# Optimization experiments

Hardware: AMD Instinct MI355X
Metric: run time of the kernel (lower is better)

## Reference

```python
import math
import jax, jax.numpy as jnp
from jax import lax

D_MODEL = 1024
BATCH = 32
SEQ = 2048
DEPTH = 4

HEAD_DIM = 64
QBLOCK = 128
A_HEADS = 8
A_KV = 2
A_WINDOW = 128
B_HEADS = 8
B_KV = 2
CMP_BLOCK = 32
CMP_STRIDE = 16
CMP_HIDDEN = 128
SEL_BLOCK = 64
SEL_TOPN = 16
B_WINDOW = 512
SEL_QCHUNK = 16
C_HEADS = 8
BRANCH_WIDTH = 512
N_BRANCH = 3
REL_BUCKETS = 32
REL_MAX_DIST = 128
D_FF = 2816
FFN_RES = 0.5
N_SUB = 3
EPS = 1e-6
IN_WIDTH = (A_HEADS + 2 * A_KV) * HEAD_DIM + (B_HEADS + 6 * B_KV) * HEAD_DIM + 3 * B_HEADS + 3 * C_HEADS * HEAD_DIM + N_BRANCH * D_MODEL


def in_layout():
    widths = [
        ("a_q", A_HEADS * HEAD_DIM), ("a_k", A_KV * HEAD_DIM), ("a_v", A_KV * HEAD_DIM),
        ("b_q", B_HEADS * HEAD_DIM),
        ("b_k_cmp", B_KV * HEAD_DIM), ("b_v_cmp", B_KV * HEAD_DIM),
        ("b_k_slc", B_KV * HEAD_DIM), ("b_v_slc", B_KV * HEAD_DIM),
        ("b_k_win", B_KV * HEAD_DIM), ("b_v_win", B_KV * HEAD_DIM),
        ("b_gate", 3 * B_HEADS),
        ("c_q", C_HEADS * HEAD_DIM), ("c_k", C_HEADS * HEAD_DIM), ("c_v", C_HEADS * HEAD_DIM),
        ("merge_gate", N_BRANCH * D_MODEL),
    ]
    out, off = {}, 0
    for name, w in widths:
        out[name] = (off, off + w)
        off += w
    return out


def rms_norm(x, gain):
    x32 = x.astype(jnp.float32)
    y = x32 * lax.rsqrt(jnp.mean(x32 * x32, axis=-1, keepdims=True) + EPS)
    return (y * gain.astype(jnp.float32)).astype(x.dtype)


def swiglu(h, w_gate, w_up, w_down):
    return (jax.nn.silu(h @ w_gate) * (h @ w_up)) @ w_down


def t5_bucket(dist):
    max_exact = REL_BUCKETS // 2
    d = jnp.maximum(dist, 0)
    ratio = jnp.log(jnp.maximum(d, 1).astype(jnp.float32) / max_exact) / math.log(REL_MAX_DIST / max_exact)
    large = jnp.minimum(max_exact + (ratio * (REL_BUCKETS - max_exact)).astype(jnp.int32), REL_BUCKETS - 1)
    return jnp.where(d < max_exact, d, large)


def masked_softmax(logits, mask):
    logits = jnp.where(mask, logits.astype(jnp.float32), -1e30)
    m = jnp.max(logits, axis=-1, keepdims=True)
    e = jnp.where(mask, jnp.exp(logits - m), 0.0)
    s = jnp.sum(e, axis=-1, keepdims=True)
    return e / jnp.where(s > 0, s, 1.0)


def band_bias(table, window):
    dist = window + jnp.arange(QBLOCK)[:, None] - jnp.arange(window + QBLOCK)[None, :]
    return jnp.moveaxis(table[t5_bucket(dist)], -1, 0).astype(jnp.float32)


def banded_attention(q, k, v, bias, window, sink):
    bsz, g, hpg, s, dh = q.shape
    nblk = s // QBLOCK
    span = window + QBLOCK
    kp = jnp.pad(k, ((0, 0), (0, 0), (window, 0), (0, 0)))
    vp = jnp.pad(v, ((0, 0), (0, 0), (window, 0), (0, 0)))
    qb = jnp.moveaxis(q.reshape(bsz, g, hpg, nblk, QBLOCK, dh), 3, 0)
    iq = jnp.arange(QBLOCK)[:, None]
    jk = jnp.arange(span)[None, :]
    dist = window + iq - jk
    in_band = (dist >= 0) & (dist < window)
    scale = 1.0 / math.sqrt(dh)

    def block(args):
        qi, blk = args
        start = blk * QBLOCK
        kb = lax.dynamic_slice_in_dim(kp, start, span, axis=2)
        vb = lax.dynamic_slice_in_dim(vp, start, span, axis=2)
        mask = in_band & (start - window + jk >= 0)
        logits = jnp.einsum('bghqd,bgkd->bghqk', qi, kb).astype(jnp.float32) * scale + bias
        logits = jnp.where(mask, logits, -1e30)
        if sink is None:
            p = jax.nn.softmax(logits, axis=-1)
        else:
            sk = sink.astype(jnp.float32)[None, :, :, None, None]
            m = jnp.maximum(jnp.max(logits, axis=-1, keepdims=True), sk)
            e = jnp.exp(logits - m)
            p = e / (jnp.sum(e, axis=-1, keepdims=True) + jnp.exp(sk - m))
        return jnp.einsum('bghqk,bgkd->bghqd', p.astype(vb.dtype), vb)

    out = lax.map(block, (qb, jnp.arange(nblk)))
    return jnp.moveaxis(out, 0, 3).reshape(bsz, g, hpg, s, dh)


def swa_sink_attention(q, k, v, sinks, rel_table_a):
    bsz, s, _ = q.shape
    hpg = A_HEADS // A_KV
    qh = q.reshape(bsz, s, A_KV, hpg, HEAD_DIM).transpose(0, 2, 3, 1, 4)
    kh = k.reshape(bsz, s, A_KV, HEAD_DIM).transpose(0, 2, 1, 3)
    vh = v.reshape(bsz, s, A_KV, HEAD_DIM).transpose(0, 2, 1, 3)
    bias = band_bias(rel_table_a, A_WINDOW).reshape(A_KV, hpg, QBLOCK, A_WINDOW + QBLOCK)
    o = banded_attention(qh, kh, vh, bias, A_WINDOW, sinks.reshape(A_KV, hpg))
    return o.transpose(0, 3, 1, 2, 4).reshape(bsz, s, A_HEADS * HEAD_DIM)


def nsa_compress(kv, pos, w1, w2):
    bsz, s, _ = kv.shape
    ncmp = (s - CMP_BLOCK) // CMP_STRIDE + 1
    kv_r = kv.reshape(bsz, s, B_KV, HEAD_DIM)
    idx = jnp.arange(ncmp)[:, None] * CMP_STRIDE + jnp.arange(CMP_BLOCK)[None, :]
    blocks = kv_r[:, idx] + pos[None, None, :, None, :]
    flat = blocks.transpose(0, 3, 1, 2, 4).reshape(bsz, B_KV, ncmp, CMP_BLOCK * HEAD_DIM)
    return jax.nn.gelu(flat @ w1) @ w2


def nsa_selected_attention(qh, k_slc, v_slc, sel_idx, rel_table_b):
    bsz, g, hpg, s, dh = qh.shape
    nsel = s // SEL_BLOCK
    n_top = sel_idx.shape[-1]
    nk = n_top * SEL_BLOCK
    nchunk = s // SEL_QCHUNK
    kb = k_slc.reshape(bsz, nsel, SEL_BLOCK, g, dh).transpose(0, 3, 1, 2, 4)
    vb = v_slc.reshape(bsz, nsel, SEL_BLOCK, g, dh).transpose(0, 3, 1, 2, 4)
    qc = jnp.moveaxis(qh.reshape(bsz, g, hpg, nchunk, SEL_QCHUNK, dh), 3, 0)
    ic = jnp.moveaxis(sel_idx.reshape(bsz, g, nchunk, SEL_QCHUNK, n_top), 2, 0)
    tc = jnp.arange(s).reshape(nchunk, SEL_QCHUNK)
    table = rel_table_b.reshape(REL_BUCKETS, g, hpg).transpose(1, 0, 2)
    gidx = jnp.arange(g)[None, :, None, None]
    gather = jax.vmap(jax.vmap(lambda blocks, ix: blocks[ix]))
    scale = 1.0 / math.sqrt(dh)

    def chunk(args):
        qi, ii, ti = args
        kg = gather(kb, ii).reshape(bsz, g, SEL_QCHUNK, nk, dh)
        vg = gather(vb, ii).reshape(bsz, g, SEL_QCHUNK, nk, dh)
        kpos = (ii[..., None] * SEL_BLOCK + jnp.arange(SEL_BLOCK)).reshape(bsz, g, SEL_QCHUNK, nk)
        dist = ti[None, None, :, None] - kpos
        bias = jnp.moveaxis(table[gidx, t5_bucket(dist)], -1, 2)
        logits = jnp.einsum('bghqd,bgqkd->bghqk', qi, kg).astype(jnp.float32) * scale + bias
        p = masked_softmax(logits, (dist >= 0)[:, :, None])
        return jnp.einsum('bghqk,bgqkd->bghqd', p.astype(vg.dtype), vg)

    out = lax.map(chunk, (qc, ic, tc))
    return jnp.moveaxis(out, 0, 3).reshape(bsz, g, hpg, s, dh)


def nsa_attention(q, k_cmp, v_cmp, k_slc, v_slc, k_win, v_win, gate_logits, cmp_pos, cmp_w1, cmp_w2, rel_table_b):
    bsz, s, _ = q.shape
    g, hpg = B_KV, B_HEADS // B_KV
    qh = q.reshape(bsz, s, g, hpg, HEAD_DIM).transpose(0, 2, 3, 1, 4)
    t = jnp.arange(s)
    scale = 1.0 / math.sqrt(HEAD_DIM)
    kc = nsa_compress(k_cmp, cmp_pos[0], cmp_w1[0], cmp_w2[0])
    vc = nsa_compress(v_cmp, cmp_pos[1], cmp_w1[1], cmp_w2[1])
    ncmp = kc.shape[2]
    cstart = jnp.arange(ncmp) * CMP_STRIDE
    cmp_mask = (cstart + CMP_BLOCK - 1)[None, :] <= t[:, None]
    logits_c = jnp.einsum('bghsd,bgnd->bghsn', qh, kc).astype(jnp.float32) * scale
    p_cmp = masked_softmax(logits_c, cmp_mask)
    o_cmp = jnp.einsum('bghsn,bgnd->bghsd', p_cmp.astype(vc.dtype), vc)
    nsel = s // SEL_BLOCK
    sstart = jnp.arange(nsel) * SEL_BLOCK
    overlap = ((cstart[:, None] < sstart[None, :] + SEL_BLOCK) & (cstart[:, None] + CMP_BLOCK > sstart[None, :])).astype(jnp.float32)
    imp = jnp.einsum('bgsn,nj->bgsj', jnp.sum(p_cmp, axis=2), overlap)
    cur = t // SEL_BLOCK
    jsel = jnp.arange(nsel)[None, :]
    forced = (jsel == 0) | (jsel == cur[:, None]) | (jsel == cur[:, None] - 1)
    future = sstart[None, :] > t[:, None]
    prio = jnp.where(forced, jnp.inf, jnp.where(future, -jnp.inf, imp))
    _, sel_idx = lax.top_k(prio, min(SEL_TOPN, nsel))
    o_slc = nsa_selected_attention(qh, k_slc, v_slc, sel_idx, rel_table_b)
    kw = k_win.reshape(bsz, s, g, HEAD_DIM).transpose(0, 2, 1, 3)
    vw = v_win.reshape(bsz, s, g, HEAD_DIM).transpose(0, 2, 1, 3)
    bias_w = band_bias(rel_table_b, B_WINDOW).reshape(g, hpg, QBLOCK, B_WINDOW + QBLOCK)
    o_win = banded_attention(qh, kw, vw, bias_w, B_WINDOW, None)
    gates = jax.nn.sigmoid(gate_logits.astype(jnp.float32)).reshape(bsz, s, 3, g, hpg).transpose(2, 0, 3, 4, 1)[..., None]
    gates = gates.astype(q.dtype)
    o = gates[0] * o_cmp + gates[1] * o_slc + gates[2] * o_win
    return o.transpose(0, 3, 1, 2, 4).reshape(bsz, s, B_HEADS * HEAD_DIM)


def stick_breaking_attention(q, k, v):
    bsz, s, _ = q.shape
    qh = q.reshape(bsz, s, C_HEADS, HEAD_DIM).transpose(0, 2, 1, 3)
    kh = k.reshape(bsz, s, C_HEADS, HEAD_DIM).transpose(0, 2, 1, 3)
    vh = v.reshape(bsz, s, C_HEADS, HEAD_DIM).transpose(0, 2, 1, 3)
    scale = 1.0 / math.sqrt(HEAD_DIM)
    outs = []
    for blk in range(s // QBLOCK):
        s0, s1 = blk * QBLOCK, (blk + 1) * QBLOCK
        z = jnp.einsum('bhqd,bhkd->bhqk', qh[:, :, s0:s1], kh[:, :, :s1]).astype(jnp.float32) * scale
        strict = jnp.arange(s1)[None, :] < jnp.arange(s0, s1)[:, None]
        log_keep = jnp.where(strict, jax.nn.log_sigmoid(-z), 0.0)
        later = lax.cumsum(log_keep, axis=3, reverse=True) - log_keep
        w = jnp.where(strict, jnp.exp(jax.nn.log_sigmoid(z) + later), 0.0)
        outs.append(jnp.einsum('bhqk,bhkd->bhqd', w.astype(vh.dtype), vh[:, :, :s1]))
    o = jnp.concatenate(outs, axis=2)
    return o.transpose(0, 2, 1, 3).reshape(bsz, s, C_HEADS * HEAD_DIM)


def token_mixing(u, w_in, sinks, cmp_pos, cmp_w1, cmp_w2, w_branch, w_out, rel_bias):
    lay = in_layout()

    def proj(name):
        a, b = lay[name]
        return u @ w_in[:, a:b]

    y_a = swa_sink_attention(proj("a_q"), proj("a_k"), proj("a_v"), sinks, rel_bias[:, :A_HEADS])
    y_b = nsa_attention(proj("b_q"), proj("b_k_cmp"), proj("b_v_cmp"), proj("b_k_slc"), proj("b_v_slc"),
                        proj("b_k_win"), proj("b_v_win"), proj("b_gate"), cmp_pos, cmp_w1, cmp_w2,
                        rel_bias[:, A_HEADS:A_HEADS + B_HEADS])
    y_c = stick_breaking_attention(proj("c_q"), proj("c_k"), proj("c_v"))
    bsz, s, _ = u.shape
    gates = jax.nn.sigmoid(proj("merge_gate")).reshape(bsz, s, N_BRANCH, D_MODEL)
    merged = (gates[:, :, 0] * (y_a @ w_branch[0]) + gates[:, :, 1] * (y_b @ w_branch[1])
              + gates[:, :, 2] * (y_c @ w_branch[2]))
    return merged @ w_out


# ... rest of the reference not shown
```

## Files before the change

### kernel.hip

```cpp
#include <hip/hip_runtime.h>
#include <hip/hip_cooperative_groups.h>
#include <cstdio>
#include <cstdint>
namespace cg = cooperative_groups;

#ifndef MK_PER_PHASE_LAUNCH
#define MK_PER_PHASE_LAUNCH 0
#endif

#ifndef PHMASK
#define PHMASK 0xFFFF
#endif
#define PHON(k) ((PHMASK >> (k)) & 1)
#ifndef REPMASK
#define REPMASK 0
#endif
#define NREP(k) (1 + ((REPMASK >> (k)) & 1))
#define LAS __attribute__((address_space(3)))
typedef unsigned short bf16_t;
typedef short bf16x8 __attribute__((ext_vector_type(8)));
typedef float f32x4 __attribute__((ext_vector_type(4)));
typedef float f32x2 __attribute__((ext_vector_type(2)));
typedef unsigned u32x4 __attribute__((ext_vector_type(4)));
typedef unsigned u32x2 __attribute__((ext_vector_type(2)));
// ... 182 lines not shown
    PG8_STAGE(PG8_SB(1, 0), cB + kstep, voffB); PG8_STAGE(PG8_SA(1, 0), cA + kstep, voffA); PG8_STAGE(PG8_SB(1, 1), cB + hstep + kstep, voffB);
    PG8_WAIT_V(6); PG8_BAR;
    for (;;) {
        const bool has_next = S.next(ui + 1, nxt);
        const char* nA = has_next ? nxt.A : cA; const char* nB = has_next ? nxt.B : cB;
        const int nt = cur.nt;
        for (int t = 0; t < nt; t += 2) {
            const bool last = (t == nt - 2);
            const char* a1 = cA + (size_t)(t + 1) * kstep;
            const char* a2 = last ? nA : cA + (size_t)(t + 2) * kstep; const char* b2 = last ? nB : cB + (size_t)(t + 2) * kstep;
            const char* a3 = a2 + kstep; const char* b3 = b2 + kstep;
            PG8_LDB(B0, 0, 0); PG8_LDB(B1, 0, 1); PG8_SCHED; PG8_LDA(At, 0, 0); PG8_STAGE(PG8_SA(1, 1), a1 + hstep, voffA);
            PG8_WAIT_V(8); PG8_WAIT_L(0); PG8_BAR; PG8_MMA(0, 0, At, B0); PG8_MMA(0, 1, At, B1); PG8_BAR; PG8_SCHED;
            PG8_LDA(At, 0, 1); PG8_STAGE(PG8_SB(0, 0), b2, voffB); PG8_STAGE(PG8_SB(0, 1), b2 + hstep, voffB); PG8_STAGE(PG8_SA(0, 0), a2, voffA);
            PG8_WAIT_V(8); PG8_WAIT_L(0); PG8_BAR; PG8_MMA(1, 0, At, B0); PG8_MMA(1, 1, At, B1); PG8_BAR; PG8_SCHED;
            PG8_LDB(B0, 1, 0); PG8_LDB(B1, 1, 1); PG8_SCHED; PG8_LDA(At, 1, 0); PG8_STAGE(PG8_SA(0, 1), a2 + hstep, voffA);
            PG8_WAIT_V(8); PG8_WAIT_L(0); PG8_BAR; PG8_MMA(0, 0, At, B0); PG8_MMA(0, 1, At, B1); PG8_BAR; PG8_SCHED;
            PG8_LDA(At, 1, 1); PG8_STAGE(PG8_SB(1, 0), b3, voffB); PG8_STAGE(PG8_SB(1, 1), b3 + hstep, voffB); PG8_STAGE(PG8_SA(1, 0), a3, voffA);
            PG8_WAIT_V(8); PG8_WAIT_L(0); PG8_BAR; PG8_MMA(1, 0, At, B0); PG8_MMA(1, 1, At, B1); PG8_BAR; PG8_SCHED;
        }
        if (wr == 0) PG8_BAR;
        E(acc, cur, wr, wc, fr, fq);
        if (!has_next) break;
#pragma unroll
        for (int a = 0; a < 2; ++a)
#pragma unroll
            for (int b = 0; b < 2; ++b)
#pragma unroll
                for (int m = 0; m < 4; ++m)
#pragma unroll
                    for (int n = 0; n < 2; ++n) acc[a][b][m][n] = (f32x4){0.f, 0.f, 0.f, 0.f};
        cur = nxt; cA = nA; cB = nB; ++ui;
        if (wr == 1) PG8_BAR;
    }
    PG8_WAIT_V(0);
    PG8_BAR;
#undef PG8_SA
#undef PG8_SB
#undef PG8_STAGE
#undef PG8_LDA
#undef PG8_LDB
#undef PG8_MMA
#undef PG8_WAIT_V
#undef PG8_WAIT_L
#undef PG8_BAR
#undef PG8_SCHED
}
}

struct Args {
    const float* in[17]; float* out; unsigned char* ws; int ph_lo, ph_hi;
};

__device__ __forceinline__ void phase_mods(LAS unsigned char* lds, const float* c, const float* ada_w, const float* ada_b, float* mods) {
    LAS float* sc = (LAS float*)lds;
    int tid_ = threadIdx.x; asm volatile("" : "+v"(tid_)); const int tid = tid_;
    for (int e = tid; e < 32 * 1024; e += 512) { const int b = e >> 10, k = e & 1023; const float v = c[e]; sc[k * 32 + b] = v * sigmoidf_(v); }
    __syncthreads();
    constexpr int NCOLT = DEPTH * 9216;
    for (int it = blockIdx.x; it < NCOLT / 512; it += (gridDim.x > 144 ? 72 : gridDim.x)) {
        const int n = it * 512 + tid, l = n / 9216, col = n % 9216;
        const float* w = ada_w + (size_t)l * 1024 * 9216 + col;
        float acc[32];
#pragma unroll
        for (int b = 0; b < 32; ++b) acc[b] = 0.f;
#pragma unroll 4
        for (int k = 0; k < 1024; ++k) { const float wv = w[(size_t)k * 9216];
#pragma unroll
            for (int q = 0; q < 8; ++q) { const f32x4 cv = *(const LAS f32x4*)(sc + k * 32 + q * 4); acc[q * 4 + 0] += wv * cv.x; acc[q * 4 + 1] += wv * cv.y; acc[q * 4 + 2] += wv * cv.z; acc[q * 4 + 3] += wv * cv.w; } }
        const float bb = ada_b[l * 9216 + col];
#pragma unroll
        for (int b = 0; b < 32; ++b) mods[((size_t)l * 32 + b) * 9216 + col] = acc[b] + bb;
    }
    __syncthreads();
}

__device__ __forceinline__ int wmap(int mode, int n) {
    if (mode == 0) return n;
    if (mode == 1) return ((n >> 2) << 3) + (n & 3);
    if (mode == 2) return ((n >> 2) << 3) + 4 + (n & 3);
    if (n < 2048) return n;
    if (n < 2072) return C_BG + (n - 2048);
    if (n < 3608) return n - 24;
    return NIN + (n - 3608);
}
__device__ __forceinline__ void tr_item(const float* W, int K, int N, bf16_t* WT, int mode, LAS float* scr, int item, int lane, int ldT = 0) {
    if (ldT == 0) ldT = K;
    const int nblk = (N + 31) / 32, kb = item / nblk, nb = item % nblk, k0 = 64 * kb, n0 = 32 * nb;
    const int qn = n0 + 4 * (lane & 7); const bool ok = qn < N;
#pragma unroll
    for (int i = 0; i < 8; ++i) { const int kk = 8 * i + (lane >> 3); const f32x4 v = ok ? *(const f32x4*)(W + (size_t)(k0 + kk) * N + qn) : (f32x4){0.f, 0.f, 0.f, 0.f};
        LAS float* d = scr + kk * 33 + 4 * (lane & 7); d[0] = v.x; d[1] = v.y; d[2] = v.z; d[3] = v.w; }
    asm volatile("s_waitcnt lgkmcnt(0)" ::: "memory");
    const int c = lane & 7;
#pragma unroll
    for (int j = 0; j < 4; ++j) { const int n = (lane >> 3) + 8 * j; const LAS float* s = scr + (8 * c) * 33 + n;
        u32x4 o; o.x = cvtpk(s[0 * 33], s[1 * 33]); o.y = cvtpk(s[2 * 33], s[3 * 33]); o.z = cvtpk(s[4 * 33], s[5 * 33]); o.w = cvtpk(s[6 * 33], s[7 * 33]);
        if (n0 + n < N) *(u32x4*)(WT + (size_t)wmap(mode, n0 + n) * ldT + k0 + 8 * c) = o; }
    asm volatile("s_waitcnt lgkmcnt(0)" ::: "memory");
}
__device__ __forceinline__ void phase_conv(LAS unsigned char* lds, const Args& a, int l, int wg0, int nwg) {
    int tid_ = threadIdx.x; asm volatile("" : "+v"(tid_));
    const int lane = tid_ & 63, wid = __builtin_amdgcn_readfirstlane(tid_ >> 6), gw = ((int)blockIdx.x - wg0) * 8 + wid, NGW = nwg * 8;
    LAS float* scr = (LAS float*)(lds + wid * 8704);
    bf16_t* Wb = (bf16_t*)(a.ws + WS_W);
    const float* wg = a.in[7] + (size_t)l * 2 * DM * FF; const float* wu = a.in[8] + (size_t)l * 2 * DM * FF; const float* wd = a.in[9] + (size_t)l * 2 * FF * DM;
    const float* win = a.in[10] + (size_t)l * DM * INW; const float* w1 = a.in[13] + (size_t)l * 2 * 2048 * 128; const float* w2 = a.in[14] + (size_t)l * 2 * 128 * 64;
    const float* wb = a.in[15] + (size_t)l * 3 * 512 * DM; const float* wo = a.in[16] + (size_t)l * DM * DM;
    constexpr int I_G = (DM / 64) * (FF / 32), I_D = (FF / 64) * (DM / 32), I_IN = (DM / 64) * ((INW + 31) / 32), I_B = (512 / 64) * (DM / 32), I_O = (DM / 64) * (DM / 32),
                  I_1 = (2048 / 64) * (128 / 32), I_2 = (128 / 64) * (64 / 32);
    constexpr int NITEMS = 4 * I_G + 2 * I_D + I_IN + 3 * I_B + I_O + 2 * I_1 + 2 * I_2;
    for (int it = gw; it < NITEMS; it += NGW) {
        int r = it;
        if (r < 4 * I_G) { const int j = r / (2 * I_G), gu = (r / I_G) & 1; tr_item((gu ? wu : wg) + (size_t)j * DM * FF, DM, FF, Wb + W_GU + (size_t)j * 5632 * DM, 1 + gu, scr, r % I_G, lane); continue; } r -= 4 * I_G;
        if (r < 2 * I_D) { const int j = r / I_D; tr_item(wd + (size_t)j * FF * DM, FF, DM, Wb + W_D + (size_t)j * DM * FF, 0, scr, r % I_D, lane); continue; } r -= 2 * I_D;
        if (r < I_IN) { tr_item(win, DM, INW, Wb + W_IN, 3, scr, r, lane); continue; } r -= I_IN;
        if (r < 3 * I_B) { const int j = r / I_B; tr_item(wb + (size_t)j * 512 * DM, 512, DM, (bf16_t*)(a.ws + WS_WB) + (size_t)j * DM * 1024, 0, scr, r % I_B, lane, 1024); continue; } r -= 3 * I_B;
        if (r < I_O) { tr_item(wo, DM, DM, Wb + W_O, 0, scr, r, lane); continue; } r -= I_O;
        if (r < 2 * I_1) { const int j = r / I_1; tr_item(w1 + (size_t)j * 2048 * 128, 2048, 128, Wb + W_1 + (size_t)j * 128 * 2048, 0, scr, r % I_1, lane); continue; } r -= 2 * I_1;
        { const int j = r / I_2; tr_item(w2 + (size_t)j * 128 * 64, 128, 64, Wb + W_2 + (size_t)j * 64 * 128, 0, scr, r % I_2, lane); }
    }
    { const int tot = (NIN - QP) * DM / 8; for (int e = gw * 64 + lane; e < tot; e += NGW * 64) *(u32x4*)(Wb + W_IN + (size_t)QP * DM + (size_t)e * 8) = (u32x4){0u, 0u, 0u, 0u}; }
    { const float* pos = a.in[12] + (size_t)l * 2 * 2048; float* hb = (float*)(a.ws + WS_HB);
      for (int o = gw; o < 256; o += NGW) { const int ty = o >> 7, hid = o & 127; float s = 0.f;
          for (int k = lane; k < 2048; k += 64) s += pos[ty * 2048 + k] * w1[((size_t)ty * 2048 + k) * 128 + hid];
// ... 190 lines not shown
                float mx = -1e30f;
#pragma unroll
                for (int nt = 0; nt < 4; ++nt)
#pragma unroll
                    for (int j = 0; j < 4; ++j) { const int dist = dbase - (16 * nt + j); const bool valid = (unsigned)dist < (unsigned)W;
                        const unsigned di = (unsigned)dist < 127u ? (unsigned)dist : 127u;
                        const float lg = valid ? (s[qt][nt][j] * C1 + lut[di]) : -1e30f; s[qt][nt][j] = lg; mx = fmaxf(mx, lg); }
                mx = fmaxf(mx, __shfl_xor(mx, 16)); mx = fmaxf(mx, __shfl_xor(mx, 32));
                mnew = fmaxf(mrun[qt], mx); alpha = __builtin_amdgcn_exp2f(mrun[qt] - mnew);
#pragma unroll
                for (int nt = 0; nt < 4; ++nt)
#pragma unroll
                    for (int j = 0; j < 4; ++j) s[qt][nt][j] = __builtin_amdgcn_exp2f(s[qt][nt][j] - mnew);
            }
            float ps = 0.f;
#pragma unroll
            for (int nt = 0; nt < 4; ++nt) ps += (s[qt][nt][0] + s[qt][nt][1]) + (s[qt][nt][2] + s[qt][nt][3]);
            lrun[qt] = lrun[qt] * alpha + ps;
            if (__any(mnew > mrun[qt])) {
#pragma unroll
                for (int dt = 0; dt < 4; ++dt) o[qt][dt] = o[qt][dt] * alpha; }
            mrun[qt] = mnew;
        }
        bf16x8 pb[2][2];
#pragma unroll
        for (int qt = 0; qt < 2; ++qt)
#pragma unroll
            for (int p = 0; p < 2; ++p) { u32x4 w; w.x = cvtpk(s[qt][2 * p][0], s[qt][2 * p][1]); w.y = cvtpk(s[qt][2 * p][2], s[qt][2 * p][3]);
                w.z = cvtpk(s[qt][2 * p + 1][0], s[qt][2 * p + 1][1]); w.w = cvtpk(s[qt][2 * p + 1][2], s[qt][2 * p + 1][3]); pb[qt][p] = __builtin_bit_cast(bf16x8, w); }
#pragma unroll
        for (int dt = 0; dt < 4; ++dt)
#pragma unroll
            for (int p = 0; p < 2; ++p) {
#pragma unroll
                for (int qt = 0; qt < 2; ++qt) o[qt][dt] = MFMA16(vfr[dt][p], pb[qt][p], o[qt][dt]); }
        }
        LDS_BARRIER();
        kb = kbn; kbn = kbnn; buf ^= 1;
    }
#pragma unroll
    for (int qt = 0; qt < 2; ++qt) { float l = lrun[qt]; l += __shfl_xor(l, 16); l += __shfl_xor(l, 32);
        const float inv = 1.f / l;
#pragma unroll
        for (int dt = 0; dt < 4; ++dt) o[qt][dt] = o[qt][dt] * inv; }
}

constexpr int AW_VT = 0, AW_LUT = 8 * ATT_TILE;
template <int MODE>
__device__ __forceinline__ void attn_wave(LAS unsigned char* lds, const bf16_t* qkv, bf16_t* Yout, const float* sinks, int wi) {
    int tid_ = threadIdx.x; asm volatile("" : "+v"(tid_));
    const int lane = tid_ & 63, wid = __builtin_amdgcn_readfirstlane(tid_ >> 6), c = lane & 15, g = lane >> 4;
    constexpr float LOG2E = 1.4426950408889634f, C1 = 0.125f * LOG2E;
    constexpr int NQT = 4;
    const int qb = (MODE == MODE_A) ? (wi & 127) : (wi & 31), h = (MODE == MODE_A) ? ((wi >> 7) & 1) * 4 : ((wi >> 5) & 7), b = wi >> 8;
    const int q0 = (MODE == MODE_A) ? qb * 16 : qb * 64;
    constexpr int QSTEP = (MODE == MODE_A) ? 0 : 16, HSTEP = (MODE == MODE_A) ? 1 : 0;
    const bf16_t* base = qkv + (size_t)b * SEQ * QP;
    const bf16_t* qp = base + (MODE == MODE_A ? C_AQ + h * 64 : C_CQ + h * 64);
    const bf16_t* kp = base + (MODE == MODE_A ? C_AK + (h >> 2) * 64 : C_CK + h * 64);
    const bf16_t* vp = base + (MODE == MODE_A ? C_AV + (h >> 2) * 64 : C_CV + h * 64);
    LAS unsigned char* Vs = lds + AW_VT + wid * ATT_TILE;
    const LAS float* lutp = (const LAS float*)(lds + AW_LUT) + h * 128;
    bf16x8 qf[NQT][2];
#pragma unroll
    for (int qt = 0; qt < NQT; ++qt)
#pragma unroll
        for (int ks = 0; ks < 2; ++ks) qf[qt][ks] = *(const bf16x8*)(qp + (size_t)(q0 + qt * QSTEP + c) * QP + qt * HSTEP * 64 + ks * 32 + g * 8);
    f32x4 o[NQT][4];
#pragma unroll
    for (int qt = 0; qt < NQT; ++qt)
#pragma unroll
        for (int dt = 0; dt < 4; ++dt) o[qt][dt] = (f32x4){0.f, 0.f, 0.f, 0.f};
    float mrun[NQT], lrun[NQT], carry[NQT];
#pragma unroll
    for (int qt = 0; qt < NQT; ++qt) { mrun[qt] = -1e30f; lrun[qt] = 0.f; carry[qt] = 0.f; }
    const int kb_hi = (MODE == MODE_A) ? ((q0 + 15) >> 5) : ((q0 + 63) >> 5);
    int kb_lo = 0;
    if (MODE == MODE_A) { const int lo = q0 - 127; kb_lo = lo > 0 ? (lo >> 5) : 0; }
    for (int kb = kb_hi; kb >= kb_lo; --kb) {
        const int k0 = kb * 32;
        u32x4 vr[4];
#pragma unroll
        for (int i = 0; i < 4; ++i) { const int e = lane + 64 * i; vr[i] = *(const u32x4*)(vp + (size_t)(k0 + (e >> 3)) * QP + (e & 7) * 8); }
        bf16x8 kf[2][2];
#pragma unroll
        for (int nt = 0; nt < 2; ++nt)
#pragma unroll
            for (int ks = 0; ks < 2; ++ks) kf[nt][ks] = *(const bf16x8*)(kp + (size_t)(k0 + 16 * nt + c) * QP + ks * 32 + g * 8);
#pragma unroll
        for (int i = 0; i < 4; ++i) { const int e = lane + 64 * i; *(LAS u32x4*)(Vs + (e >> 3) * KPB + (e & 7) * 16) = vr[i]; }
        bf16x8 vfr[4];
        { const LAS unsigned char* vb = Vs + (4 * g + (c >> 2)) * KPB + (c & 3) * 8;
#pragma unroll
          for (int dt = 0; dt < 4; ++dt) vfr[dt] = vfrag(vb + dt * 32); }
        __builtin_amdgcn_sched_barrier(0);
#pragma unroll
        for (int qt = 0; qt < NQT; ++qt) {
            bool live = (k0 <= q0 + QSTEP * qt + 15);
            if (MODE == MODE_A) live = live && (q0 + QSTEP * qt - (k0 + 31) < 128);
            if (MODE == MODE_C) { const bool dq = __all(carry[qt] < -150.1f); live = live && !dq; }
            if (!live) continue;
            f32x4 s[2];
#pragma unroll
            for (int nt = 0; nt < 2; ++nt) { f32x4 z = (f32x4){0.f, 0.f, 0.f, 0.f}; z = MFMA16(kf[nt][0], qf[qt][0], z); s[nt] = MFMA16(kf[nt][1], qf[qt][1], z); }
            const int dbase = q0 + QSTEP * qt + c - k0 - 4 * g;
            if (MODE == MODE_A) {
                float mx = -1e30f;
#pragma unroll
                for (int nt = 0; nt < 2; ++nt)
#pragma unroll
                    for (int j = 0; j < 4; ++j) { const int dist = dbase - (16 * nt + j); const bool valid = (unsigned)dist < 128u;
                        const float bias2 = lutp[qt * HSTEP * 128 + (dist & 127)];
                        const float lg = valid ? (s[nt][j] * C1 + bias2) : -1e30f; s[nt][j] = lg; mx = fmaxf(mx, lg); }
                mx = fmaxf(mx, __shfl_xor(mx, 16)); mx = fmaxf(mx, __shfl_xor(mx, 32));
                const float mnew = fmaxf(mrun[qt], mx); const float alpha = __builtin_amdgcn_exp2f(mrun[qt] - mnew); mrun[qt] = mnew;
                float ps = 0.f;
#pragma unroll
                for (int nt = 0; nt < 2; ++nt)
#pragma unroll
                    for (int j = 0; j < 4; ++j) { const float p = __builtin_amdgcn_exp2f(s[nt][j] - mnew); s[nt][j] = p; ps += p; }
                lrun[qt] = lrun[qt] * alpha + ps;
#pragma unroll
                for (int dt = 0; dt < 4; ++dt) o[qt][dt] = o[qt][dt] * alpha;
            } else {
                float lk[2][4], c4[2];
#pragma unroll
                for (int nt = 0; nt < 2; ++nt) { c4[nt] = 0.f;
#pragma unroll
                    for (int j = 0; j < 4; ++j) { const bool valid = (dbase - (16 * nt + j)) > 0; const float z = s[nt][j] * C1;
                        const float e = __builtin_amdgcn_exp2f(-fabsf(z));
                        const float sp = fmaxf(z, 0.f) + __builtin_amdgcn_logf(1.f + e);
                        lk[nt][j] = valid ? -sp : 0.f; s[nt][j] = valid ? (z - sp) : -1e30f; c4[nt] += lk[nt][j]; } }
                float after = 0.f;
#pragma unroll
                for (int nt = 1; nt >= 0; --nt) {
                    const float v1 = __shfl_xor(c4[nt], 16), v2 = __shfl_xor(c4[nt], 32), v3 = __shfl_xor(c4[nt], 48);
                    const float G = (((g ^ 1) > g) ? v1 : 0.f) + (((g ^ 2) > g) ? v2 : 0.f) + (((g ^ 3) > g) ? v3 : 0.f);
                    const float T = c4[nt] + v1 + v2 + v3;
                    float sfx = carry[qt] + after + G;
#pragma unroll
                    for (int j = 3; j >= 0; --j) { const float w = __builtin_amdgcn_exp2f(s[nt][j] + sfx); s[nt][j] = w; sfx += lk[nt][j]; }
                    after += T;
                }
                carry[qt] += after;
            }
            u32x4 w; w.x = cvtpk(s[0][0], s[0][1]); w.y = cvtpk(s[0][2], s[0][3]); w.z = cvtpk(s[1][0], s[1][1]); w.w = cvtpk(s[1][2], s[1][3]);
            const bf16x8 pb = __builtin_bit_cast(bf16x8, w);
#pragma unroll
            for (int dt = 0; dt < 4; ++dt) o[qt][dt] = MFMA16(vfr[dt], pb, o[qt][dt]);
        }
        if (MODE == MODE_C) {
            bool dn = (k0 <= q0);
#pragma unroll
            for (int qt = 0; qt < NQT; ++qt) dn = dn && (carry[qt] < -150.1f);
            if (__all(dn)) break;
        }
    }
    if (MODE == MODE_A) {
#pragma unroll
        for (int qt = 0; qt < NQT; ++qt) { float l = lrun[qt]; l += __shfl_xor(l, 16); l += __shfl_xor(l, 32);
            const float sk2 = sinks[h + qt * HSTEP] * LOG2E;
            l += __builtin_amdgcn_exp2f(sk2 - mrun[qt]);
            const float inv = 1.f / l;
#pragma unroll
            for (int dt = 0; dt < 4; ++dt) o[qt][dt] = o[qt][dt] * inv; }
    }
#pragma unroll
    for (int qt = 0; qt < NQT; ++qt) { const size_t row = (size_t)b * SEQ + q0 + qt * QSTEP + c;
        u32x2 pk[4];
#pragma unroll
        for (int dt = 0; dt < 4; ++dt) { pk[dt].x = cvtpk(o[qt][dt][0], o[qt][dt][1]); pk[dt].y = cvtpk(o[qt][dt][2], o[qt][dt][3]); }
        store_row16(Yout + row * YP + (h + qt * HSTEP) * 64, g, pk); }
}

__device__ __forceinline__ void item_attn_b(LAS unsigned char* lds, const bf16_t* qkv, bf16_t* Yb, const bf16_t* Ycmp, const float* relb, const unsigned* selm, int it) {
    const int t64 = 31 - (it >> 6), gk = it & 1, b = (it >> 1) & 31; const int q0 = t64 * 64; const bf16_t* base = qkv + (size_t)b * SEQ * QP;
    int tid_ = threadIdx.x; asm volatile("" : "+v"(tid_));
    const int lane = tid_ & 63, wid = tid_ >> 6, c = lane & 15, g = lane >> 4;
    const int h = gk * 4 + (wid & 3), qw0 = q0 + (wid >> 2) * 32;
    f32x4 o1[2][4], o2[2][4];
    attn_pass<MODE_BSLC>(lds, base, gk, q0, relb + 8, selm + ((size_t)b * 2 + gk) * SEQ, o1);
    attn_pass<MODE_BWIN>(lds, base, gk, q0, relb + 8, nullptr, o2);
#pragma unroll
    for (int qt = 0; qt < 2; ++qt) { const size_t row = (size_t)b * SEQ + qw0 + qt * 16 + c;
        const float g1 = sigmoidf_(bf2f(qkv[row * QP + C_BG + 8 + h])), g2 = sigmoidf_(bf2f(qkv[row * QP + C_BG + 16 + h]));
        const int par = g & 1;
#pragma unroll
        for (int pr = 0; pr < 2; ++pr) {
            const f32x4 ra = o1[qt][2 * pr] * g1 + o2[qt][2 * pr] * g2, rb = o1[qt][2 * pr + 1] * g1 + o2[qt][2 * pr + 1] * g2;
            float lo[4], hi[4];
#pragma unroll
            for (int e = 0; e < 4; ++e) { const auto sw = __builtin_amdgcn_permlane16_swap(__float_as_uint(ra[e]), __float_as_uint(rb[e]), false, false); lo[e] = __uint_as_float(sw[0]); hi[e] = __uint_as_float(sw[1]); }
            const int dofs = h * 64 + 16 * (2 * pr + par) + 4 * (g - par);
            const u32x4 old = *(const u32x4*)(Ycmp + row * 512 + dofs);
            u32x4 w; w.x = cvtpk(lo[0] + bflo(old.x), lo[1] + bfhi(old.x)); w.y = cvtpk(lo[2] + bflo(old.y), lo[3] + bfhi(old.y));
            w.z = cvtpk(hi[0] + bflo(old.z), hi[1] + bfhi(old.z)); w.w = cvtpk(hi[2] + bflo(old.w), hi[3] + bfhi(old.w));
            *(u32x4*)(Yb + row * YP + dofs) = w; } }
}

__device__ __forceinline__ void item_cmpk(const bf16_t* qkv, const bf16_t* Wb, const float* hb, bf16_t* KC, int it, int wsub) {
    int tid_ = threadIdx.x; asm volatile("" : "+v"(tid_));
    const int lane = tid_ & 63, wid = wsub, c = lane & 15, g = lane >> 4;
    const int ty = it & 1, gk = (it >> 1) & 1, b = it >> 2;
    const int n = 16 * wid + c, nn = n < 127 ? n : 126;
    const bf16_t* src = qkv + ((size_t)b * SEQ + 16 * nn) * QP + (ty ? C_BVC : C_BKC) + gk * 64 + g * 8;
    const bf16_t* w1t = Wb + W_1 + (size_t)ty * 128 * 2048 + (size_t)c * 2048 + g * 8;
    f32x4 hT[8];
#pragma unroll
    for (int ht = 0; ht < 8; ++ht) hT[ht] = (f32x4){0.f, 0.f, 0.f, 0.f};
#pragma unroll 2
    for (int ks = 0; ks < 64; ++ks) {
        const bf16x8 bfrag = *(const bf16x8*)(src + (size_t)(ks >> 1) * QP + (ks & 1) * 32);
#pragma unroll
        for (int ht = 0; ht < 8; ++ht) { const bf16x8 afrag = *(const bf16x8*)(w1t + (size_t)ht * 16 * 2048 + ks * 32); hT[ht] = MFMA16(afrag, bfrag, hT[ht]); }
    }
#pragma unroll
    for (int ht = 0; ht < 8; ++ht)
#pragma unroll
        for (int j = 0; j < 4; ++j) { const float x = hT[ht][j] + hb[ty * 128 + 16 * ht + 4 * g + j]; const float u = 0.7978845608028654f * (x + 0.044715f * x * x * x);
            const float th = 1.f - 2.f * fast_rcp(1.f + __expf(2.f * u)); hT[ht][j] = 0.5f * x * (1.f + th); }
    f32x4 oT[4];
#pragma unroll
    for (int dt = 0; dt < 4; ++dt) oT[dt] = (f32x4){0.f, 0.f, 0.f, 0.f};
    const bf16_t* w2t = Wb + W_2 + (size_t)ty * 64 * 128;
#pragma unroll
// ... 150 lines not shown
            asm volatile("s_waitcnt vmcnt(0)" ::: "memory");
        }
    }
    __syncthreads();
}

constexpr int NPHASES = 2 + DEPTH * 13;

__global__ void __launch_bounds__(512, 2) mega_fwd(Args a) {
    extern __shared__ __attribute__((aligned(16))) unsigned char lds_raw[];
    LAS unsigned char* lds = (LAS unsigned char*)lds_raw;
    cg::grid_group grid = cg::this_grid();
    volatile LAS unsigned* bst = (volatile LAS unsigned*)(lds + LDS_BYTES - 16);
    if (threadIdx.x < 4) bst[threadIdx.x] = 0u;
    __syncthreads();
    const XcdBarrier xbar = xcd_barrier_post((unsigned*)a.ws + 1024, bst);
    const int G = gridDim.x;
    const int lo = a.ph_lo, hi = a.ph_hi;
    unsigned char* ws = a.ws;
    float* mods = (float*)(ws + WS_MOD); bf16_t* KC = (bf16_t*)(ws + WS_KC); unsigned* selm = (unsigned*)(ws + WS_SEL); const float* hb = (const float*)(ws + WS_HB);
    bf16_t* Wb = (bf16_t*)(ws + WS_W); bf16_t* H = (bf16_t*)(ws + WS_H); bf16_t* BIG = (bf16_t*)(ws + WS_BIG); bf16_t* Y = (bf16_t*)(ws + WS_Y);
    bf16_t* Ya = Y; bf16_t* Yb = Y + 512; bf16_t* Yc = Y + (size_t)M * YP; bf16_t* Ycmp = (bf16_t*)(ws + WS_YCMP); bf16_t* WbT = (bf16_t*)(ws + WS_WB); bf16_t* MG = BIG + (size_t)64 * MiB / 2;
    const float* x_in = a.in[0]; const float* relb = a.in[2]; const float* ln_pre = a.in[5]; const float* ln_post = a.in[6];
    enum { K_MODS, K_INIT, K_G1, K_G2, K_ROW, K_GIN, K_ATT1, K_CMP, K_ATTB, K_FUSED, K_OUT };
    for (int ph = lo; ph < hi; ++ph) {
        int kind, l = 0, i = 0;
        if (ph == 0) kind = K_MODS; else if (ph == 1) kind = K_INIT;
        else { const int r = ph - 2; l = r / 13; const int q = r - 13 * l;
            if (q < 3) { i = 0; kind = q == 0 ? K_G1 : q == 1 ? K_G2 : K_ROW; }
            else if (q < 10) { i = 1; kind = q == 3 ? K_GIN : q == 4 ? K_ATT1 : q == 5 ? K_CMP : q == 6 ? K_ATTB : q == 7 ? K_FUSED : q == 8 ? K_OUT : K_ROW; }
            else { i = 2; kind = q == 10 ? K_G1 : q == 11 ? K_G2 : K_ROW; } }
        const int nrep = NREP(kind);
        for (int rep = 0; rep < nrep; ++rep) {
        if (rep) xcd_barrier(xbar);
        if (kind == K_G1 || kind == K_G2 || kind == K_GIN || kind == K_FUSED || kind == K_OUT) {
            const int j = i >> 1;
            pg8::Gemm g; pg8::EpiGen E; pg8::StaticOrder S_;
            E.sG = BIG + (size_t)blockIdx.x * 131072; E.sM = E.sG + 65536;
            const bf16_t* Ag; const bf16_t* Bg; int Nn, Kk;
            if (kind == K_G1) { Ag = H; Bg = Wb + W_GU + (size_t)j * 5632 * DM; Nn = 5632; Kk = DM; S_.em = 2; E.O = BIG; E.ldc = FF; E.ncols = 5632; }
            else if (kind == K_G2) { Ag = BIG; Bg = Wb + W_D + (size_t)j * DM * FF; Nn = DM; Kk = FF; S_.em = 0; E.O = Y; E.ldc = DM; E.ncols = DM; }
            else if (kind == K_GIN) { Ag = H; Bg = Wb + W_IN; Nn = NIN; Kk = DM; S_.em = 0; E.O = BIG; E.ldc = QP; E.ncols = QP; }
            else if (kind == K_FUSED) { Ag = H; Bg = Wb + W_IN + (size_t)NIN * DM; Nn = DM; Kk = DM; S_.em = 5; E.O = MG; E.ldc = DM; E.ncols = DM; }
            else { Ag = MG; Bg = Wb + W_O; Nn = DM; Kk = DM; S_.em = 0; E.O = Y; E.ldc = DM; E.ncols = DM; }
            g.ld = Kk;
            S_.init(M, Nn, G, (int)blockIdx.x);
            S_.A = (const char*)Ag; S_.B = (const char*)Bg; S_.tstep = (size_t)256 * Kk * 2; S_.nt = Kk / 64;
            S_.fused = (kind == K_FUSED) ? 1 : 0;
            S_.Hh = (const char*)H; S_.Wmg = (const char*)(Wb + W_IN + (size_t)NIN * DM); S_.Yab = (const char*)Y; S_.Yc = (const char*)Yc; S_.WbT = (const char*)WbT;
            { int tq_ = threadIdx.x; asm volatile("" : "+v"(tq_)); pg8::utab_build(lds, S_, tq_); }
            pg8::TabSched T_{lds};
            pg8::gemm_phase<pg8::EpiGen>(lds, g, T_, E);
        } else if (kind == K_MODS) {
            if (G > 144) { if ((int)blockIdx.x < 72) phase_mods(lds, a.in[1], a.in[3], a.in[4], mods); else phase_conv(lds, a, 0, 72, G - 72); }
            else { phase_mods(lds, a.in[1], a.in[3], a.in[4], mods); phase_conv(lds, a, 0, 0, G); }
        } else if (kind == K_INIT || kind == K_ROW) {
            const bool init = (kind == K_INIT);
            const bool last = (!init && l == DEPTH - 1 && i == 2);
            const int ln_ = init ? 0 : (i == 2 ? l + 1 : l), in_ = init ? 0 : (i == 2 ? 0 : i + 1);
            if (!init && i == 2 && !last) phase_conv(lds, a, l + 1, 0, G);
            const bool first = init || (l == 0 && i == 0), l3i1 = (!init && l == DEPTH - 1 && i == 1);
            const void* xs_ = first ? (const void*)x_in : last ? (const void*)Yc : (const void*)a.out;
            void* xd_ = l3i1 ? (void*)Yc : (void*)a.out;
            phase_rowwise(xs_, !first, xd_, !last, Y, H, mods, l, i, ln_post + ((size_t)l * 3 + i) * DM, i == 1 ? 1.0f : 0.5f, last ? 0 : ln_, in_, ln_pre + ((size_t)(last ? 0 : ln_) * 3 + in_) * DM, !init, !last);
        } else if (kind == K_ATT1) {
            {
                LAS float* lt = (LAS float*)(lds + AW_LUT);
                int t0_ = threadIdx.x; asm volatile("" : "+v"(t0_));
                for (int e = t0_; e < 8 * 128; e += 512) lt[e] = relb[(int)T5B[e & 127] * 16 + (e >> 7)] * 1.4426950408889634f;
                __syncthreads();
            }
            int t1_ = threadIdx.x; asm volatile("" : "+v"(t1_));
            const int wv = blockIdx.x * 8 + __builtin_amdgcn_readfirstlane(t1_ >> 6), NWV = G * 8;
            (void)wv; (void)NWV;
            unsigned* qctr = (unsigned*)a.ws + 8192 + ph;
            for (;;) {
                unsigned v_ = 0u; if ((t1_ & 63) == 0) v_ = atomicAdd(qctr, 1u);
                const int it = (int)__builtin_amdgcn_readfirstlane(v_);
                if (it >= 1024 + 8192 + 8192) break;
                if (it < 1024) item_cmpk(BIG, Wb, hb, KC, it >> 3, it & 7);
                else if (it < 1024 + 8192) attn_wave<MODE_C>(lds, BIG, Yc, nullptr, it - 1024);
                else attn_wave<MODE_A>(lds, BIG, Ya, a.in[11] + l * 8, it - 1024 - 8192);
            }
        } else if (kind == K_CMP) {
            for (int it = blockIdx.x; it < 1024; it += G) item_attn_cmp(lds, BIG, KC, Ycmp, selm, it);
        } else {
            unsigned* qctr = (unsigned*)a.ws + 8192 + ph;
            volatile LAS unsigned* qslot = (volatile LAS unsigned*)(lds + LDS_BYTES - 32);
            for (;;) {
                __syncthreads();
                if (threadIdx.x == 0) qslot[0] = atomicAdd(qctr, 1u);
                __syncthreads();
                const int it = (int)qslot[0];
                if (it >= 2048) break;
                item_attn_b(lds, BIG, Yb, Ycmp, relb, selm, it);
            }
        }
        __syncthreads();
        }
        if (ph + 1 < hi) { if (ph == 0) grid.sync(); else xcd_barrier(xbar); }
    }
}

extern "C" void kernel_launch(void* const* d_in, const int* in_sizes, int n_in, void* d_out, int out_size, void* d_ws, size_t ws_size, hipStream_t stream) {
    static int grid = 0;
    if (grid == 0) {
        if (n_in != 17 || in_sizes[0] != M * DM || out_size != M * DM || ws_size < WS_END) { fprintf(stderr, "kernel_launch: unexpected shapes / workspace (n_in %d ws %zu)\n", n_in, ws_size); grid = -1; return; }
        int dev = 0, cus = 0, per_cu = 0;
// ... 22 lines not shown
```

Before: 18.80 ms.

## Split adaLN mods GEMV over K halves and retile sliding-window attention waves

```diff
diff --git a/kernel.hip b/kernel.hip
--- a/kernel.hip
+++ b/kernel.hip
@@ -258,25 +258,37 @@
     const float* in[17]; float* out; unsigned char* ws; int ph_lo, ph_hi;
 };
 
-__device__ __forceinline__ void phase_mods(LAS unsigned char* lds, const float* c, const float* ada_w, const float* ada_b, float* mods) {
+__device__ __forceinline__ void phase_mods(LAS unsigned char* lds, const float* c, const float* ada_w, const float* ada_b, float* mods, int nwg) {
     LAS float* sc = (LAS float*)lds;
+    LAS float* red = (LAS float*)(lds + 131072);
     int tid_ = threadIdx.x; asm volatile("" : "+v"(tid_)); const int tid = tid_;
     for (int e = tid; e < 32 * 1024; e += 512) { const int b = e >> 10, k = e & 1023; const float v = c[e]; sc[k * 32 + b] = v * sigmoidf_(v); }
     __syncthreads();
     constexpr int NCOLT = DEPTH * 9216;
-    for (int it = blockIdx.x; it < NCOLT / 512; it += (gridDim.x > 144 ? 72 : gridDim.x)) {
-        const int n = it * 512 + tid, l = n / 9216, col = n % 9216;
-        const float* w = ada_w + (size_t)l * 1024 * 9216 + col;
+    const int cl = tid & 255, kh = tid >> 8;
+    for (int it = blockIdx.x; it < NCOLT / 256; it += nwg) {
+        const int n = it * 256 + cl, l = n / 9216, col = n % 9216;
+        const float* w = ada_w + (size_t)l * 1024 * 9216 + col + (size_t)kh * 512 * 9216;
+        const LAS float* scp = sc + kh * 512 * 32;
         float acc[32];
 #pragma unroll
         for (int b = 0; b < 32; ++b) acc[b] = 0.f;
 #pragma unroll 4
-        for (int k = 0; k < 1024; ++k) { const float wv = w[(size_t)k * 9216];
-#pragma unroll
-            for (int q = 0; q < 8; ++q) { const f32x4 cv = *(const LAS f32x4*)(sc + k * 32 + q * 4); acc[q * 4 + 0] += wv * cv.x; acc[q * 4 + 1] += wv * cv.y; acc[q * 4 + 2] += wv * cv.z; acc[q * 4 + 3] += wv * cv.w; } }
+        for (int k = 0; k < 512; ++k) { const float wv = w[(size_t)k * 9216];
+#pragma unroll
+            for (int q = 0; q < 8; ++q) { const f32x4 cv = *(const LAS f32x4*)(scp + k * 32 + q * 4); acc[q * 4 + 0] += wv * cv.x; acc[q * 4 + 1] += wv * cv.y; acc[q * 4 + 2] += wv * cv.z; acc[q * 4 + 3] += wv * cv.w; } }
         const float bb = ada_b[l * 9216 + col];
 #pragma unroll
-        for (int b = 0; b < 32; ++b) mods[((size_t)l * 32 + b) * 9216 + col] = acc[b] + bb;
+        for (int r = 0; r < 4; ++r) {
+            if (kh == 1) {
+#pragma unroll
+                for (int j = 0; j < 8; ++j) red[cl * 8 + j] = acc[8 * r + j]; }
+            __syncthreads();
+            if (kh == 0) {
+#pragma unroll
+                for (int j = 0; j < 8; ++j) mods[((size_t)l * 32 + 8 * r + j) * 9216 + col] = acc[8 * r + j] + red[cl * 8 + j] + bb; }
+            __syncthreads();
+        }
     }
     __syncthreads();
 }
@@ -573,9 +585,7 @@
     const int lane = tid_ & 63, wid = __builtin_amdgcn_readfirstlane(tid_ >> 6), c = lane & 15, g = lane >> 4;
     constexpr float LOG2E = 1.4426950408889634f, C1 = 0.125f * LOG2E;
     constexpr int NQT = 4;
-    const int qb = (MODE == MODE_A) ? (wi & 127) : (wi & 31), h = (MODE == MODE_A) ? ((wi >> 7) & 1) * 4 : ((wi >> 5) & 7), b = wi >> 8;
-    const int q0 = (MODE == MODE_A) ? qb * 16 : qb * 64;
-    constexpr int QSTEP = (MODE == MODE_A) ? 0 : 16, HSTEP = (MODE == MODE_A) ? 1 : 0;
+    const int qb = wi & 31, h = (wi >> 5) & 7, b = wi >> 8; const int q0 = qb * 64;
     const bf16_t* base = qkv + (size_t)b * SEQ * QP;
     const bf16_t* qp = base + (MODE == MODE_A ? C_AQ + h * 64 : C_CQ + h * 64);
     const bf16_t* kp = base + (MODE == MODE_A ? C_AK + (h >> 2) * 64 : C_CK + h * 64);
@@ -586,7 +596,7 @@
 #pragma unroll
     for (int qt = 0; qt < NQT; ++qt)
 #pragma unroll
-        for (int ks = 0; ks < 2; ++ks) qf[qt][ks] = *(const bf16x8*)(qp + (size_t)(q0 + qt * QSTEP + c) * QP + qt * HSTEP * 64 + ks * 32 + g * 8);
+        for (int ks = 0; ks < 2; ++ks) qf[qt][ks] = *(const bf16x8*)(qp + (size_t)(q0 + qt * 16 + c) * QP + ks * 32 + g * 8);
     f32x4 o[NQT][4];
 #pragma unroll
     for (int qt = 0; qt < NQT; ++qt)
@@ -595,7 +605,7 @@
     float mrun[NQT], lrun[NQT], carry[NQT];
 #pragma unroll
     for (int qt = 0; qt < NQT; ++qt) { mrun[qt] = -1e30f; lrun[qt] = 0.f; carry[qt] = 0.f; }
-    const int kb_hi = (MODE == MODE_A) ? ((q0 + 15) >> 5) : ((q0 + 63) >> 5);
+    const int kb_hi = (q0 + 63) >> 5;
     int kb_lo = 0;
     if (MODE == MODE_A) { const int lo = q0 - 127; kb_lo = lo > 0 ? (lo >> 5) : 0; }
     for (int kb = kb_hi; kb >= kb_lo; --kb) {
@@ -617,21 +627,21 @@
         __builtin_amdgcn_sched_barrier(0);
 #pragma unroll
         for (int qt = 0; qt < NQT; ++qt) {
-            bool live = (k0 <= q0 + QSTEP * qt + 15);
-            if (MODE == MODE_A) live = live && (q0 + QSTEP * qt - (k0 + 31) < 128);
+            bool live = (k0 <= q0 + 16 * qt + 15);
+            if (MODE == MODE_A) live = live && (q0 + 16 * qt - (k0 + 31) < 128);
             if (MODE == MODE_C) { const bool dq = __all(carry[qt] < -150.1f); live = live && !dq; }
             if (!live) continue;
             f32x4 s[2];
 #pragma unroll
             for (int nt = 0; nt < 2; ++nt) { f32x4 z = (f32x4){0.f, 0.f, 0.f, 0.f}; z = MFMA16(kf[nt][0], qf[qt][0], z); s[nt] = MFMA16(kf[nt][1], qf[qt][1], z); }
-            const int dbase = q0 + QSTEP * qt + c - k0 - 4 * g;
+            const int dbase = q0 + 16 * qt + c - k0 - 4 * g;
             if (MODE == MODE_A) {
                 float mx = -1e30f;
 #pragma unroll
                 for (int nt = 0; nt < 2; ++nt)
 #pragma unroll
                     for (int j = 0; j < 4; ++j) { const int dist = dbase - (16 * nt + j); const bool valid = (unsigned)dist < 128u;
-                        const float bias2 = lutp[qt * HSTEP * 128 + (dist & 127)];
+                        const float bias2 = lutp[dist & 127];
                         const float lg = valid ? (s[nt][j] * C1 + bias2) : -1e30f; s[nt][j] = lg; mx = fmaxf(mx, lg); }
                 mx = fmaxf(mx, __shfl_xor(mx, 16)); mx = fmaxf(mx, __shfl_xor(mx, 32));
                 const float mnew = fmaxf(mrun[qt], mx); const float alpha = __builtin_amdgcn_exp2f(mrun[qt] - mnew); mrun[qt] = mnew;
@@ -678,20 +688,20 @@
         }
     }
     if (MODE == MODE_A) {
+        const float sk2 = sinks[h] * LOG2E;
 #pragma unroll
         for (int qt = 0; qt < NQT; ++qt) { float l = lrun[qt]; l += __shfl_xor(l, 16); l += __shfl_xor(l, 32);
-            const float sk2 = sinks[h + qt * HSTEP] * LOG2E;
             l += __builtin_amdgcn_exp2f(sk2 - mrun[qt]);
             const float inv = 1.f / l;
 #pragma unroll
             for (int dt = 0; dt < 4; ++dt) o[qt][dt] = o[qt][dt] * inv; }
     }
 #pragma unroll
-    for (int qt = 0; qt < NQT; ++qt) { const size_t row = (size_t)b * SEQ + q0 + qt * QSTEP + c;
+    for (int qt = 0; qt < NQT; ++qt) { const size_t row = (size_t)b * SEQ + q0 + qt * 16 + c;
         u32x2 pk[4];
 #pragma unroll
         for (int dt = 0; dt < 4; ++dt) { pk[dt].x = cvtpk(o[qt][dt][0], o[qt][dt][1]); pk[dt].y = cvtpk(o[qt][dt][2], o[qt][dt][3]); }
-        store_row16(Yout + row * YP + (h + qt * HSTEP) * 64, g, pk); }
+        store_row16(Yout + row * YP + h * 64, g, pk); }
 }
 
 __device__ __forceinline__ void item_attn_b(LAS unsigned char* lds, const bf16_t* qkv, bf16_t* Yb, const bf16_t* Ycmp, const float* relb, const unsigned* selm, int it) {
@@ -948,8 +958,8 @@
             pg8::TabSched T_{lds};
             pg8::gemm_phase<pg8::EpiGen>(lds, g, T_, E);
         } else if (kind == K_MODS) {
-            if (G > 144) { if ((int)blockIdx.x < 72) phase_mods(lds, a.in[1], a.in[3], a.in[4], mods); else phase_conv(lds, a, 0, 72, G - 72); }
-            else { phase_mods(lds, a.in[1], a.in[3], a.in[4], mods); phase_conv(lds, a, 0, 0, G); }
+            if (G > 200) { if ((int)blockIdx.x < 144) phase_mods(lds, a.in[1], a.in[3], a.in[4], mods, 144); else phase_conv(lds, a, 0, 144, G - 144); }
+            else { phase_mods(lds, a.in[1], a.in[3], a.in[4], mods, G); phase_conv(lds, a, 0, 0, G); }
         } else if (kind == K_INIT || kind == K_ROW) {
             const bool init = (kind == K_INIT);
             const bool last = (!init && l == DEPTH - 1 && i == 2);
```

Result: no change. 18.51 ms (-1.5%).
